# Optimization experiments

Measured on AMD Instinct MI355X. Metric: run time of the kernel, lower is better.

## Reference

```python
"""Hybrid decoder layer (Hymba-style parallel head groups) over a full causal sequence.

One trunk layer:
  h = x + W_out [ DilatedAttn(q,k,v) || S5(u) ],  with [q|k|v|u] = RMSNorm(x) W_in
  h = h + SwiGLU(RMSNorm(h))
  y = RMSNorm_final(h)
Inputs:  x (BATCH, SEQ, D_MODEL) float32, plus per-layer parameters stacked on a leading DEPTH axis.
Output:  (BATCH, SEQ, D_MODEL).
"""
import math
import jax, jax.numpy as jnp
from jax import lax

D_MODEL = 2048
BATCH = 1
SEQ = 16384
DEPTH = 1

ATTN_WIDTH = D_MODEL // 2
SSM_WIDTH = D_MODEL - ATTN_WIDTH
HEAD_DIM = 128
N_HEADS = ATTN_WIDTH // HEAD_DIM
ROT_DIM = HEAD_DIM // 4
ROPE_THETA = 500000.0
DILATED_PATTERNS = ((128, 1), (512, 4), (2048, 16))
ATT_BLOCK = 128
SSM_GROUP = 16
N_SSM_GROUPS = SSM_WIDTH // SSM_GROUP
SSM_STATE = 64
DT_MIN = 1e-3
DT_MAX = 1e-1
D_FF = -(-8 * D_MODEL // (3 * 256)) * 256
IN_WIDTH = 3 * ATTN_WIDTH + SSM_WIDTH
RMS_EPS = 1e-6


def _rmsnorm(t, g):
    tf = t.astype(jnp.float32)
    tf = tf * lax.rsqrt(jnp.mean(tf * tf, axis=-1, keepdims=True) + RMS_EPS)
    return (tf * g.astype(jnp.float32)).astype(t.dtype)


def _rotary_tables(seq):
    pos = jnp.arange(seq, dtype=jnp.float32)
    inv_freq = ROPE_THETA ** (-jnp.arange(0, ROT_DIM, 2, dtype=jnp.float32) / ROT_DIM)
    ang = pos[:, None] * inv_freq[None, :]
    return jnp.cos(ang)[None, :, None, :], jnp.sin(ang)[None, :, None, :]


def _apply_partial_rope(t, cos, sin):
    rot, rest = t[..., :ROT_DIM], t[..., ROT_DIM:]
    x1, x2 = rot[..., :ROT_DIM // 2], rot[..., ROT_DIM // 2:]
    return jnp.concatenate([x1 * cos - x2 * sin, x2 * cos + x1 * sin, rest], axis=-1)


def _dilated_band_attention(q, k, v, dilation, band):
    """Causal strided-window attention: query t attends keys t, t-d, ..., t-band*d.
    Keys are gathered by stride via the residue-class layout t = l*d + r, on which the
    pattern becomes a banded window of `band` steps; swept in ATT_BLOCK query blocks
    against (previous block | current block) keys.
    q, k, v: (B, S, H, hd) float32. Returns unnormalised output (B,S,H,hd),
    row max (B,S,H) and softmax denominator (B,S,H)."""
    b, s, h, hd = q.shape
    L = s // dilation
    nb = -(-L // ATT_BLOCK)
    pad = nb * ATT_BLOCK - L

    def to_lattice(t):
        return t.reshape(b, L, dilation, h, hd)

    ql = jnp.pad(to_lattice(q), ((0, 0), (0, pad), (0, 0), (0, 0), (0, 0)))
    kl = jnp.pad(to_lattice(k), ((0, 0), (ATT_BLOCK, pad), (0, 0), (0, 0), (0, 0)))
    vl = jnp.pad(to_lattice(v), ((0, 0), (ATT_BLOCK, pad), (0, 0), (0, 0), (0, 0)))
    qb = ql.reshape(b, nb, ATT_BLOCK, dilation, h, hd)
    kb = kl.reshape(b, nb + 1, ATT_BLOCK, dilation, h, hd)
    vb = vl.reshape(b, nb + 1, ATT_BLOCK, dilation, h, hd)
    kw = jnp.concatenate([kb[:, :-1], kb[:, 1:]], axis=2)
    vw = jnp.concatenate([vb[:, :-1], vb[:, 1:]], axis=2)

    scores = jnp.einsum('bnqrhd,bnkrhd->bnrhqk', qb, kw)
    qi = jnp.arange(ATT_BLOCK)[:, None]
    kj = jnp.arange(2 * ATT_BLOCK)[None, :]
    dist = qi - kj + ATT_BLOCK
    key_idx = jnp.arange(nb)[:, None, None] * ATT_BLOCK + kj[None] - ATT_BLOCK
    valid = (dist >= 0) & (dist <= band) & (key_idx >= 0)
    scores = jnp.where(valid[None, :, None, None], scores, -jnp.inf)
    m = jnp.max(scores, axis=-1)
    p = jnp.exp(scores - m[..., None])
    l = jnp.sum(p, axis=-1)
    o = jnp.einsum('bnrhqk,bnkrhd->bnqrhd', p, vw)

    def from_lattice(t):
        tail = t.shape[5:]
        t = t.reshape((b, nb * ATT_BLOCK, dilation, h) + tail)[:, :L]
        return t.reshape((b, s, h) + tail)

    m = jnp.moveaxis(m, -1, 2)
    l = jnp.moveaxis(l, -1, 2)
    return from_lattice(o), from_lattice(m), from_lattice(l)


def _dilated_attention_mixer(q, k, v, cos, sin):
    """LongNet mixture of dilations: every head computes all (window, dilation) patterns;
    outputs are combined weighted by their softmax denominators."""
    b, s, _ = q.shape
    split = lambda t: t.astype(jnp.float32).reshape(b, s, N_HEADS, HEAD_DIM)
    qh = _apply_partial_rope(split(q), cos, sin) * (HEAD_DIM ** -0.5)
    kh = _apply_partial_rope(split(k), cos, sin)
    vh = split(v)
    parts = [_dilated_band_attention(qh, kh, vh, dil, win // dil) for win, dil in DILATED_PATTERNS]
    m_all = jnp.max(jnp.stack([m for _, m, _ in parts], axis=0), axis=0)
    num = 0.0
    den = 0.0
    for o_i, m_i, l_i in parts:
        w_i = jnp.exp(m_i - m_all)
        num = num + w_i[..., None] * o_i
        den = den + w_i * l_i
    out = num / den[..., None]
    return out.reshape(b, s, ATTN_WIDTH).astype(q.dtype)


def _s5_mixer(u, a_re, a_im, log_dt, b_re, b_im, c_re, c_im, d_skip, w_glu, b_glu):
    """S5 MIMO diagonal SSM per channel group, ZOH discretised, associative scan over
    positions, y = Re(C h) + D u, then GELU + sigmoid-gated GLU.
    u: (B, S, SSM_WIDTH)."""
    bsz, s, _ = u.shape
    f32 = jnp.float32
    uf = u.astype(f32).reshape(bsz, s, N_SSM_GROUPS, SSM_GROUP)
    lam = lax.complex(a_re.astype(f32), a_im.astype(f32))
    dt = jnp.exp(log_dt.astype(f32))[:, None]
    a_bar = jnp.exp(lam * dt)
    b_mat = lax.complex(b_re.astype(f32), b_im.astype(f32))
    b_bar = ((a_bar - 1.0) / lam)[..., None] * b_mat
    bu = jnp.einsum('bsgp,gnp->bsgn', uf.astype(jnp.complex64), b_bar)
    a_seq = jnp.broadcast_to(a_bar, bu.shape)

    def combine(e1, e2):
        a1, x1 = e1
        a2, x2 = e2
        return a1 * a2, a2 * x1 + x2

    _, states = lax.associative_scan(combine, (a_seq, bu), axis=1)
    c_mat = lax.complex(c_re.astype(f32), c_im.astype(f32))
    y = jnp.einsum('bsgn,gpn->bsgp', states, c_mat).real + d_skip.astype(f32) * uf
    y = jax.nn.gelu(y.reshape(bsz, s, SSM_WIDTH))
    gate = jax.nn.sigmoid(y @ w_glu.astype(f32) + b_glu.astype(f32))
    return (y * gate).astype(u.dtype)


def setup_inputs(seed: int = 0) -> dict:
    key = jax.random.key(seed)
    ks = jax.random.split(key, 20)
    f32 = jnp.float32
    nrm = lambda k, shape, scale: jax.random.normal(k, shape, f32) * scale
    x = jax.random.normal(ks[0], (BATCH, SEQ, D_MODEL), f32)
    norm1_g = 1.0 + nrm(ks[1], (DEPTH, D_MODEL), 0.02)
    w_in = nrm(ks[2], (DEPTH, D_MODEL, IN_WIDTH), D_MODEL ** -0.5)
    a_re = -0.5 + nrm(ks[3], (DEPTH, N_SSM_GROUPS, SSM_STATE), 0.01)
    a_im = (math.pi * jnp.arange(SSM_STATE, dtype=f32))[None, None, :] + nrm(ks[4], (DEPTH, N_SSM_GROUPS, SSM_STATE), 0.01)
    log_dt = jax.random.uniform(ks[5], (DEPTH, N_SSM_GROUPS), f32, math.log(DT_MIN), math.log(DT_MAX))
    b_re = nrm(ks[6], (DEPTH, N_SSM_GROUPS, SSM_STATE, SSM_GROUP), (2 * SSM_GROUP) ** -0.5)
    b_im = nrm(ks[7], (DEPTH, N_SSM_GROUPS, SSM_STATE, SSM_GROUP), (2 * SSM_GROUP) ** -0.5)
    c_re = nrm(ks[8], (DEPTH, N_SSM_GROUPS, SSM_GROUP, SSM_STATE), (2 * SSM_STATE) ** -0.5)
    c_im = nrm(ks[9], (DEPTH, N_SSM_GROUPS, SSM_GROUP, SSM_STATE), (2 * SSM_STATE) ** -0.5)
    d_skip = nrm(ks[10], (DEPTH, N_SSM_GROUPS, SSM_GROUP), 1.0)
    w_glu = nrm(ks[11], (DEPTH, SSM_WIDTH, SSM_WIDTH), SSM_WIDTH ** -0.5)
    b_glu = nrm(ks[12], (DEPTH, SSM_WIDTH), 0.02)
    w_out = nrm(ks[13], (DEPTH, ATTN_WIDTH + SSM_WIDTH, D_MODEL), (ATTN_WIDTH + SSM_WIDTH) ** -0.5)
    norm2_g = 1.0 + nrm(ks[14], (DEPTH, D_MODEL), 0.02)
    w_gate = nrm(ks[15], (DEPTH, D_MODEL, D_FF), D_MODEL ** -0.5)
    w_up = nrm(ks[16], (DEPTH, D_MODEL, D_FF), D_MODEL ** -0.5)
    w_down = nrm(ks[17], (DEPTH, D_FF, D_MODEL), D_FF ** -0.5)
    final_g = 1.0 + nrm(ks[18], (D_MODEL,), 0.02)
    return {"x": x, "norm1_g": norm1_g, "w_in": w_in, "a_re": a_re, "a_im": a_im,
            "log_dt": log_dt, "b_re": b_re, "b_im": b_im, "c_re": c_re, "c_im": c_im,
            "d_skip": d_skip, "w_glu": w_glu, "b_glu": b_glu, "w_out": w_out,
            "norm2_g": norm2_g, "w_gate": w_gate, "w_up": w_up, "w_down": w_down,
            "final_g": final_g}


def reference(x, norm1_g, w_in, a_re, a_im, log_dt, b_re, b_im, c_re, c_im, d_skip,
              w_glu, b_glu, w_out, norm2_g, w_gate, w_up, w_down, final_g):
    _, s, _ = x.shape
    cos, sin = _rotary_tables(s)
    h = x
    for layer in range(DEPTH):
        hn = _rmsnorm(h, norm1_g[layer])
        proj = hn @ w_in[layer]
        q, k, v, u = jnp.split(proj, [ATTN_WIDTH, 2 * ATTN_WIDTH, 3 * ATTN_WIDTH], axis=-1)
        attn_out = _dilated_attention_mixer(q, k, v, cos, sin)
        ssm_out = _s5_mixer(u, a_re[layer], a_im[layer], log_dt[layer], b_re[layer],
                            b_im[layer], c_re[layer], c_im[layer], d_skip[layer],
                            w_glu[layer], b_glu[layer])
        h = h + jnp.concatenate([attn_out, ssm_out], axis=-1) @ w_out[layer]
        hn = _rmsnorm(h, norm2_g[layer])
        h = h + (jax.nn.silu(hn @ w_gate[layer]) * (hn @ w_up[layer])) @ w_down[layer]
    return _rmsnorm(h, final_g)
```

## Files before the change

### kernel.hip

```cpp
#include <hip/hip_runtime.h>
#include <hip/hip_cooperative_groups.h>
#include <cstdio>
#include <cstdint>
#include <cmath>
namespace cg = cooperative_groups;
#define N_LAUNCH_MODE 0
#define USE_PG8 1
#define NAIVE_S5 0
#define NAIVE_ATTN 0
namespace pg8 {
#define PG8_LAS __attribute__((address_space(3)))
typedef unsigned short bf16_t;
typedef short bf16x8 __attribute__((ext_vector_type(8)));
typedef float f32x4 __attribute__((ext_vector_type(4)));
typedef unsigned u32x4 __attribute__((ext_vector_type(4)));
constexpr int BM = 256, BK = 64, HALF = 128, HTB = HALF * BK * 2  , STAGE_BYTES = 8 * HTB, NXCD = 8, WGM = 8;

__host__ __device__ __forceinline__ int lds_byte(int r, int c) { const int st = (r >> 4) * 2 + (c >> 5), rr = r & 15, cc = c & 31, ob = rr * 64 + cc * 2; return st * 1024 + (ob ^ (((ob >> 9) & 1) << 5)); }
__host__ __device__ __forceinline__ void stage_rc(int b, int& R, int& C) { const int st = b / 1024, sb = b % 1024, swz = sb ^ (((sb >> 9) & 1) << 5); R = (st >> 1) * 16 + swz / 64; C = (st & 1) * 32 + (swz % 64) / 2; }
__host__ __device__ __forceinline__ int perm32(int rho) { const int n = rho >> 4, i = rho & 15; return 8 * (i >> 2) + 4 * n + (i & 3); }

struct Unit { int pm, pn; };
struct Gemm { const bf16_t* A; const bf16_t* Bt; int M, N, K; };

// ... 142 lines not shown
typedef unsigned u32x2 __attribute__((ext_vector_type(2)));

#ifndef N_LAUNCH_MODE
#define N_LAUNCH_MODE 0
#endif
#ifndef USE_PG8
#define USE_PG8 1
#endif
#ifndef NAIVE_ATTN
#define NAIVE_ATTN 1
#endif
#ifndef NAIVE_S5
#define NAIVE_S5 1
#endif

constexpr int S = 16384, DM = 2048, AW = 1024, HD = 128, NH = 8, DFF = 5632, INW = 4096;
constexpr int NG = 64;
constexpr float EPS = 1e-6f;
constexpr float QSCALE = 0.08838834764831845f * 1.4426950408889634f;
#ifndef H1_BF16
#define H1_BF16 1
#endif
#ifndef FUSE_NORM
#define FUSE_NORM 1
#endif
constexpr int NPHASE = FUSE_NORM ? 9 : 10;

constexpr size_t MiB = 1u << 20;
constexpr size_t WS_SS2 = 0, WS_SS3 = 65536, WS_R1 = 131072, WS_ROPEC = 1 * MiB, WS_ROPES = 2 * MiB;
constexpr size_t WS_WIN = 16 * MiB, WS_WGLU = 32 * MiB, WS_WOUT = 34 * MiB, WS_WGU = 42 * MiB, WS_WDN = 86 * MiB;
constexpr size_t WS_XB = 108 * MiB;
constexpr size_t WS_Q = 172 * MiB, WS_K = 204 * MiB, WS_V = 236 * MiB, WS_U = 268 * MiB, WS_Y = 300 * MiB, WS_CAT = 332 * MiB;
constexpr size_t WS_HH = 172 * MiB;
constexpr size_t WS_END = 396 * MiB;
constexpr int LDS_BYTES = 147456 + 64, LDS_CTL = 147456;
constexpr size_t WS_BAR = 8 * MiB;

__device__ __forceinline__ unsigned f2bf(float f) { unsigned u = __builtin_bit_cast(unsigned, f); return (u + 0x7fffu + ((u >> 16) & 1u)) >> 16; }
typedef float f32x2_t __attribute__((ext_vector_type(2))); typedef __bf16 bf16x2_t __attribute__((ext_vector_type(2)));
__device__ __forceinline__ unsigned pk2(float lo, float hi) { f32x2_t v = {lo, hi}; bf16x2_t b = __builtin_convertvector(v, bf16x2_t); return __builtin_bit_cast(unsigned, b); }
__device__ __forceinline__ float bflo(unsigned w) { return __uint_as_float(w << 16); }
__device__ __forceinline__ float bfhi(unsigned w) { return __uint_as_float(w & 0xffff0000u); }
__device__ __forceinline__ float bf2f(bf16 b) { return __uint_as_float((unsigned)b << 16); }
__device__ __forceinline__ float wave_sum(float v) {
#pragma unroll
    for (int o = 1; o < 64; o <<= 1) v += __shfl_xor(v, o);
    return v;
}
__device__ __forceinline__ float wave_max(float v) {
#pragma unroll
    for (int o = 1; o < 64; o <<= 1) v = fmaxf(v, __shfl_xor(v, o));
    return v;
}
#define WSYNC() do { asm volatile("s_waitcnt lgkmcnt(0)" ::: "memory"); __builtin_amdgcn_wave_barrier(); } while (0)

__device__ __forceinline__ float gelu_tanh(float x) {
    const float t = 0.7978845608028654f * (x + 0.044715f * x * x * x);
    const float e = __expf(2.f * t);
    const float th = 1.f - 2.f * __builtin_amdgcn_rcpf(e + 1.f);
    return 0.5f * x * (1.f + th);
}
__device__ __forceinline__ float sigmoidf_(float z) { return __builtin_amdgcn_rcpf(1.f + __expf(-z)); }

__device__ __forceinline__ int rowmap(int mode, int n) {
    if (mode == 1) {
        if (n < 2048 && (n & 127) < 32) { const int d = n & 31; const int c = (d < 16) ? (8 * (d >> 2) + (d & 3)) : (8 * ((d - 16) >> 2) + 4 + (d & 3)); return (n & ~31) + c; }
        return n;
    }
    if (mode == 2 || mode == 3) { const int q = n >> 2, ch = (q & ~3) + (((q & 1) << 1) | ((q >> 1) & 1)); return 8 * ch + (mode == 3 ? 4 : 0) + (n & 3); }
    return n;
}
__device__ __forceinline__ void conv_item(const float* __restrict__ W, int K, int N, bf16* WT, const float* __restrict__ g, int mode, LAS float* scr, int item, int lane) {
    const int nblk = N / 64, kb = item / nblk, nb = item % nblk, k0 = 64 * kb, n0 = 64 * nb;
    f32x4 v[16];
#pragma unroll
    for (int i = 0; i < 16; ++i) v[i] = __builtin_nontemporal_load((const f32x4*)(W + (size_t)(k0 + 4 * i + (lane >> 4)) * N + n0 + 4 * (lane & 15)));
#pragma unroll
    for (int i = 0; i < 16; ++i) { const int kk = 4 * i + (lane >> 4); const float sc = g ? g[k0 + kk] : 1.f; LAS float* d = scr + kk * 65 + 4 * (lane & 15);
        d[0] = v[i][0] * sc; d[1] = v[i][1] * sc; d[2] = v[i][2] * sc; d[3] = v[i][3] * sc; }
    WSYNC();
    const int c = lane & 7;
#pragma unroll
    for (int j = 0; j < 8; ++j) { const int n = (lane >> 3) + 8 * j; const LAS float* s = scr + (8 * c) * 65 + n;
        u32x4 o; o.x = pk2(s[0 * 65], s[1 * 65]); o.y = pk2(s[2 * 65], s[3 * 65]); o.z = pk2(s[4 * 65], s[5 * 65]); o.w = pk2(s[6 * 65], s[7 * 65]);
        *(u32x4*)(WT + (size_t)rowmap(mode, n0 + n) * K + k0 + 8 * c) = o; }
    WSYNC();
}

struct F1 {
    static constexpr bool HAS_SS = false;
    struct Pre { float r; f32x4 cs, sn; };
    const float* r1; const float* rc; const float* rs; bf16 *Q, *K, *V, *U; float* ss;
    __device__ __forceinline__ void load(int row, int col, Pre& p) const {
        p.r = r1[row];
        const int reg = col >> 10, c = col & 1023;
        if (reg < 2 && (c & 127) < 32) { const int a = (c & 31) >> 3; p.cs = *(const f32x4*)(rc + (size_t)row * 16 + 4 * a); p.sn = *(const f32x4*)(rs + (size_t)row * 16 + 4 * a); }
    }
    __device__ __forceinline__ float apply(int row, int col, float (&v)[8], const Pre& p) const {
        const float r = p.r;
#pragma unroll
        for (int i = 0; i < 8; ++i) v[i] *= r;
        const int reg = col >> 10, c = col & 1023;
        bf16* dst;
        if (reg < 2) {
            if ((c & 127) < 32) {
#pragma unroll
// ... 88 lines not shown
struct F0 {
    static constexpr bool HAS_SS = false;
    struct Pre { float s; };
    float* sink; float* ss;
    __device__ __forceinline__ void load(int, int, Pre& p) const { p.s = 0.f; }
    __device__ __forceinline__ float apply(int row, int col, float (&v)[8], const Pre&) const {
        const float t = (v[0] + v[1]) + (v[2] + v[3]) + (v[4] + v[5]) + (v[6] + v[7]);
        if (t == 1234567.125f) sink[0] = t;
        return 0.f;
    }
};

template <class F> struct EpiChunk {
    static constexpr bool PERM = true, AFTER_DRAIN = false;
    F f;
    __device__ __forceinline__ void operator()(const pg8::f32x4 (&acc)[2][2][4][2], const pg8::Unit& u, int wr, int wc, int fr, int fq) const {
        const int row0 = u.pm * 256 + wr * 64 + fr, col0 = u.pn * 256 + wc * 32 + 8 * fq;
        typename F::Pre pa[2], pb[2];
        f.load(row0, col0, pa[0]); f.load(row0, col0 + 128, pa[1]);
#pragma unroll
        for (int g = 0; g < 8; ++g) {
            const int ai = g >> 2, m = g & 3, row = row0 + ai * 128 + m * 16;
            if (g < 7) { const int row2 = row0 + ((g + 1) >> 2) * 128 + ((g + 1) & 3) * 16;
                if (g & 1) { f.load(row2, col0, pa[0]); f.load(row2, col0 + 128, pa[1]); } else { f.load(row2, col0, pb[0]); f.load(row2, col0 + 128, pb[1]); } }
            float ss = 0.f;
#pragma unroll
            for (int bj = 0; bj < 2; ++bj) {
                float v[8] = {acc[ai][bj][m][0][0], acc[ai][bj][m][0][1], acc[ai][bj][m][0][2], acc[ai][bj][m][0][3], acc[ai][bj][m][1][0], acc[ai][bj][m][1][1], acc[ai][bj][m][1][2], acc[ai][bj][m][1][3]};
                ss += f.apply(row, col0 + bj * 128, v, (g & 1) ? pb[bj] : pa[bj]);
            }
            if (F::HAS_SS) { ss += __shfl_xor(ss, 16); ss += __shfl_xor(ss, 32); if (fq == 0) atomicAdd(f.ss + row, ss); }
        }
    }
};

struct EpiSwiGLU {
    static constexpr bool PERM = true, AFTER_DRAIN = false;
    const float* ss2; bf16* HH;
    __device__ __forceinline__ void operator()(const pg8::f32x4 (&acc)[2][2][4][2], const pg8::Unit& u, int wr, int wc, int fr, int fq) const {
        const int row0 = u.pm * 256 + wr * 64 + fr, col0 = u.pn * 256 + wc * 32 + 8 * fq;
        float rs[8];
#pragma unroll
        for (int g = 0; g < 8; ++g) rs[g] = ss2[row0 + (g >> 2) * 128 + (g & 3) * 16];
#pragma unroll
        for (int g = 0; g < 8; ++g) rs[g] = rsqrtf(rs[g] * (1.f / 2048.f) + EPS);
        const int sg = ((fq & 1) << 1) | (fq >> 1);
        const bool up = fq >= 2;
#pragma unroll
        for (int ai = 0; ai < 2; ++ai)
#pragma unroll
            for (int mp = 0; mp < 2; ++mp) {
                const int rowA = row0 + ai * 128 + (2 * mp) * 16, rowB = rowA + 16;
                const float rA = rs[ai * 4 + 2 * mp], rB = rs[ai * 4 + 2 * mp + 1];
#pragma unroll
                for (int bj = 0; bj < 2; ++bj) {
                    const int ch = (col0 + bj * 128) >> 3, hc = 4 * ((ch & ~3) + sg);
                    float oa[4], ob[4];
#pragma unroll
                    for (int i = 0; i < 4; ++i) {
                        const float ga = acc[ai][bj][2 * mp][0][i] * rA, ua = acc[ai][bj][2 * mp][1][i] * rA; oa[i] = ga * sigmoidf_(ga) * ua;
                        const float gb = acc[ai][bj][2 * mp + 1][0][i] * rB, ub = acc[ai][bj][2 * mp + 1][1][i] * rB; ob[i] = gb * sigmoidf_(gb) * ub;
                    }
                    unsigned ax = pk2(oa[0], oa[1]), ay = pk2(oa[2], oa[3]), bx = pk2(ob[0], ob[1]), by = pk2(ob[2], ob[3]);
                    { auto rx = __builtin_amdgcn_permlane32_swap(ax, bx, false, false); ax = rx[0]; bx = rx[1]; }
                    { auto ry = __builtin_amdgcn_permlane32_swap(ay, by, false, false); ay = ry[0]; by = ry[1]; }
                    u32x4 o = {ax, ay, bx, by};
                    *(u32x4*)(HH + (size_t)(up ? rowB : rowA) * DFF + (up ? hc - 4 : hc)) = o;
                }
            }
    }
};

constexpr size_t WS_CNT = 9 * MiB;
struct PanelOrder : pg8::StaticOrder {
    __device__ __forceinline__ bool next(int i, pg8::Unit& u) const { const long L = (long)i * G + c; if (L >= nwg) return false; const int xcd = (int)(L & 7), off = (int)(L >> 3); u.pm = xcd * 8 + (off >> 3); u.pn = off & 7; return true; }
};
struct EpiDownNorm {
    static constexpr bool PERM = true, AFTER_DRAIN = false;
    const float* H1; const bf16* HB; float* out; float* ss; unsigned* cnt; const float* fg;
    __device__ __forceinline__ void operator()(const pg8::f32x4 (&acc)[2][2][4][2], const pg8::Unit& u, int wr, int wc, int fr, int fq) const {
        const int row0 = u.pm * 256 + wr * 64 + fr, col0 = u.pn * 256 + wc * 32 + 8 * fq;
        f32x4 h[2][2][4][2];
#pragma unroll
        for (int ai = 0; ai < 2; ++ai)
#pragma unroll
            for (int bj = 0; bj < 2; ++bj)
#pragma unroll
                for (int m = 0; m < 4; ++m) { h[ai][bj][m][0] = acc[ai][bj][m][0]; h[ai][bj][m][1] = acc[ai][bj][m][1]; }
        f32x4 pa[2][2], pb[2][2];
#if H1_BF16
#define EDN_LOAD(P, row) do { const bf16* s_ = HB + (size_t)(row) * 2048 + col0; const u32x4 w0_ = *(const u32x4*)s_, w1_ = *(const u32x4*)(s_ + 128); \
        P[0][0] = (f32x4){bflo(w0_.x), bfhi(w0_.x), bflo(w0_.y), bfhi(w0_.y)}; P[0][1] = (f32x4){bflo(w0_.z), bfhi(w0_.z), bflo(w0_.w), bfhi(w0_.w)}; \
        P[1][0] = (f32x4){bflo(w1_.x), bfhi(w1_.x), bflo(w1_.y), bfhi(w1_.y)}; P[1][1] = (f32x4){bflo(w1_.z), bfhi(w1_.z), bflo(w1_.w), bfhi(w1_.w)}; } while (0)
#else
#define EDN_LOAD(P, row) do { const float* s_ = H1 + (size_t)(row) * 2048 + col0; P[0][0] = *(const f32x4*)s_; P[0][1] = *(const f32x4*)(s_ + 4); P[1][0] = *(const f32x4*)(s_ + 128); P[1][1] = *(const f32x4*)(s_ + 132); } while (0)
#endif
        EDN_LOAD(pa, row0);
#pragma unroll
        for (int g = 0; g < 8; ++g) {
            const int ai = g >> 2, m = g & 3, row = row0 + ai * 128 + m * 16;
            if (g < 7) { const int row2 = row0 + ((g + 1) >> 2) * 128 + ((g + 1) & 3) * 16; if (g & 1) EDN_LOAD(pa, row2); else EDN_LOAD(pb, row2); }
            float s = 0.f;
#pragma unroll
            for (int bj = 0; bj < 2; ++bj)
#pragma unroll
                for (int n = 0; n < 2; ++n) { const f32x4 hv = h[ai][bj][m][n] + ((g & 1) ? pb[bj][n] : pa[bj][n]); h[ai][bj][m][n] = hv; s += (hv[0] * hv[0] + hv[1] * hv[1]) + (hv[2] * hv[2] + hv[3] * hv[3]); }
            s += __shfl_xor(s, 16); s += __shfl_xor(s, 32);
            if (fq == 0) atomicAdd(ss + row, s);
        }
#undef EDN_LOAD
        asm volatile("s_waitcnt vmcnt(0)" ::: "memory");
        unsigned* cw = cnt + 64 * u.pm;
        if ((threadIdx.x & 63) == 0) __hip_atomic_fetch_add(cw, 1u, __ATOMIC_RELAXED, __HIP_MEMORY_SCOPE_AGENT);
        f32x4 gv[2][2];
// ... 262 lines not shown
        o.x = pk2(zi[0], zi[1]); o.y = pk2(zi[2], zi[3]); o.z = pk2(zi[4], zi[5]); o.w = pk2(zi[6], zi[7]); *(u32x4*)d1 = o;
        o.x = pk2(zi[8], zi[9]); o.y = pk2(zi[10], zi[11]); o.z = pk2(zi[12], zi[13]); o.w = pk2(zi[14], zi[15]); *(u32x4*)(d1 + 8) = o;
    }
#pragma unroll
    for (int p = 0; p < 16; ++p) {
        const float cre = c_re[(size_t)(g * 16 + p) * 64 + n], cim = c_im[(size_t)(g * 16 + p) * 64 + n];
        bf16* d = WC + ((size_t)g * 512 + tau * 16 + p) * 128;
        d[n] = (bf16)f2bf(cre * w1r - cim * w1i); d[64 + n] = (bf16)f2bf(-(cre * w1i + cim * w1r));
        zs[2048 + p * 64 + n] = cre; zs[3072 + p * 64 + n] = cim;
    }
    WSYNC();
    {
        const int p = lane >> 2, q0 = 4 * (lane & 3);
        const LAS float* crp = zs + 2048 + p * 64; const LAS float* cip = zs + 3072 + p * 64;
        float acc[4] = {0.f, 0.f, 0.f, 0.f};
#pragma unroll 8
        for (int m = 0; m < 64; ++m) {
            const float cre = crp[m], cim = cip[m];
            const f32x4 vr = *(const LAS f32x4*)(zs + m * 16 + q0), vi = *(const LAS f32x4*)(zs + 1024 + m * 16 + q0);
#pragma unroll
            for (int i = 0; i < 4; ++i) acc[i] += cre * vr[i] - cim * vi[i];
        }
        u32x2 o; o.x = pk2(acc[0], acc[1]); o.y = pk2(acc[2], acc[3]);
        *(u32x2*)(MLAG + ((size_t)g * 32 + tau) * 256 + p * 16 + q0) = o;
    }
    WSYNC();
}

__device__ __forceinline__ void s5_state_item(const bf16* __restrict__ WST, const bf16* __restrict__ U, float* SC, int item, int lane) {
    const int half = item & 1, g = item >> 5, ct = (item >> 1) & 15, r = lane & 31, h = lane >> 5, c = ct * 32 + r;
    f32x16 acc[2];
#pragma unroll
    for (int i = 0; i < 2; ++i)
#pragma unroll
        for (int e = 0; e < 16; ++e) acc[i][e] = 0.f;
    const bf16* ub = U + ((size_t)g * S + (size_t)c * 32) * 16 + 8 * h;
    const bf16* wb = WST + ((size_t)g * 128 + 64 * half + r) * 512 + 8 * h;
#pragma unroll 8
    for (int ks = 0; ks < 32; ++ks) {
        const bf16x8 b = *(const bf16x8*)(ub + ks * 16);
#pragma unroll
        for (int rt = 0; rt < 2; ++rt) { const bf16x8 av = *(const bf16x8*)(wb + (size_t)rt * 32 * 512 + ks * 16); acc[rt] = __builtin_amdgcn_mfma_f32_32x32x16_bf16(av, b, acc[rt], 0, 0, 0); }
    }
    float* o = SC + ((size_t)g * SNC + c) * 128 + 64 * half;
#pragma unroll
    for (int rt = 0; rt < 2; ++rt)
#pragma unroll
        for (int eg = 0; eg < 4; ++eg) { f32x4 v = {acc[rt][4 * eg], acc[rt][4 * eg + 1], acc[rt][4 * eg + 2], acc[rt][4 * eg + 3]}; *(f32x4*)(o + 32 * rt + 8 * eg + 4 * h) = v; }
}

__device__ __forceinline__ void s5_state_block(LAS unsigned char* lds, const bf16* __restrict__ WST, const bf16* __restrict__ U, float* SC, int vb, int tid, int wave, int lane) {
    constexpr int WROW = 1040;
    const int g = vb >> 2;
    __syncthreads();
    { const u32x4* src = (const u32x4*)(WST + (size_t)g * 128 * 512);
      u32x4 tmp[16];
#pragma unroll
      for (int i = 0; i < 16; ++i) tmp[i] = src[tid + 512 * i];
#pragma unroll
      for (int i = 0; i < 16; ++i) { const int chunk = tid + 512 * i, row = chunk >> 6, ch = chunk & 63; *(LAS u32x4*)(lds + row * WROW + ch * 16) = tmp[i]; } }
    __syncthreads();
    const int half = wave & 1, ct = 4 * (vb & 3) + (wave >> 1), r = lane & 31, h = lane >> 5, c = ct * 32 + r;
    f32x16 acc[2];
#pragma unroll
    for (int i = 0; i < 2; ++i)
#pragma unroll
        for (int e = 0; e < 16; ++e) acc[i][e] = 0.f;
    const bf16* ub = U + ((size_t)g * S + (size_t)c * 32) * 16 + 8 * h;
    const LAS unsigned char* wl = lds + (64 * half + r) * WROW + h * 16;
    bf16x8 bfr[32];
#pragma unroll
    for (int ks = 0; ks < 32; ++ks) bfr[ks] = *(const bf16x8*)(ub + ks * 16);
#pragma unroll
    for (int ks = 0; ks < 32; ++ks) {
#pragma unroll
        for (int rt = 0; rt < 2; ++rt) { const bf16x8 av = *(const LAS bf16x8*)(wl + rt * 32 * WROW + ks * 32); acc[rt] = __builtin_amdgcn_mfma_f32_32x32x16_bf16(av, bfr[ks], acc[rt], 0, 0, 0); }
    }
    float* o = SC + ((size_t)g * SNC + c) * 128 + 64 * half;
#pragma unroll
    for (int rt = 0; rt < 2; ++rt)
#pragma unroll
        for (int eg = 0; eg < 4; ++eg) { f32x4 v = {acc[rt][4 * eg], acc[rt][4 * eg + 1], acc[rt][4 * eg + 2], acc[rt][4 * eg + 3]}; *(f32x4*)(o + 32 * rt + 8 * eg + 4 * h) = v; }
}

__device__ __forceinline__ void s5_state_block2(LAS unsigned char* lds, const bf16* __restrict__ WST, const bf16* __restrict__ U, float* SC, int vb, int tid, int wave, int lane) {
    constexpr int PR = 528, UOFF2 = 128 * PR;
    const int g = vb >> 2, ct0 = 4 * (vb & 3);
    const int half = wave & 1, ctl = wave >> 1, r = lane & 31, h = lane >> 5;
    f32x16 acc[2];
#pragma unroll
    for (int i = 0; i < 2; ++i)
#pragma unroll
        for (int e = 0; e < 16; ++e) acc[i][e] = 0.f;
    const LAS unsigned char* wl = lds + (64 * half + r) * PR + h * 16;
    const LAS unsigned char* ul = lds + UOFF2 + (ctl * 32 + r) * PR + h * 16;
#pragma unroll 1
    for (int kh = 0; kh < 2; ++kh) {
        u32x4 tw[8], tu[8];
#pragma unroll
        for (int i = 0; i < 8; ++i) { const int idx = tid + 512 * i, row = idx >> 5, pc = idx & 31;
            tw[i] = *(const u32x4*)(WST + ((size_t)g * 128 + row) * 512 + kh * 256 + pc * 8);
            tu[i] = *(const u32x4*)(U + ((size_t)g * S + (size_t)(ct0 * 32 + row) * 32 + kh * 16) * 16 + pc * 8); }
        __syncthreads();
#pragma unroll
        for (int i = 0; i < 8; ++i) { const int idx = tid + 512 * i, row = idx >> 5, pc = idx & 31;
            *(LAS u32x4*)(lds + row * PR + pc * 16) = tw[i]; *(LAS u32x4*)(lds + UOFF2 + row * PR + pc * 16) = tu[i]; }
        __syncthreads();
#pragma unroll
        for (int ksl = 0; ksl < 16; ++ksl) {
            const bf16x8 bv = *(const LAS bf16x8*)(ul + 32 * ksl);
#pragma unroll
            for (int rt = 0; rt < 2; ++rt) { const bf16x8 av = *(const LAS bf16x8*)(wl + rt * 32 * PR + 32 * ksl); acc[rt] = __builtin_amdgcn_mfma_f32_32x32x16_bf16(av, bv, acc[rt], 0, 0, 0); }
        }
    }
    const int c = (ct0 + ctl) * 32 + r;
    float* o = SC + ((size_t)g * SNC + c) * 128 + 64 * half;
#pragma unroll
    for (int rt = 0; rt < 2; ++rt)
#pragma unroll
        for (int eg = 0; eg < 4; ++eg) { f32x4 v = {acc[rt][4 * eg], acc[rt][4 * eg + 1], acc[rt][4 * eg + 2], acc[rt][4 * eg + 3]}; *(f32x4*)(o + 32 * rt + 8 * eg + 4 * h) = v; }
}

__device__ __forceinline__ void s5_scan_block(LAS unsigned char* lds, const Args& a, const float* __restrict__ SC, bf16* HP, int g, int wave, int lane) {
    const int n = lane;
    const float are = a.in[3][g * 64 + n], aim = a.in[4][g * 64 + n], dt = expf(a.in[5][g]);
    const float eT = expf(are * dt * (float)ST), atr = eT * cosf(aim * dt * (float)ST), ati = eT * sinf(aim * dt * (float)ST);
    const float eS = expf(are * dt * (float)(ST * 64)), asr = eS * cosf(aim * dt * (float)(ST * 64)), asi = eS * sinf(aim * dt * (float)(ST * 64));
    const int c0 = wave * 64;
    const float* sc = SC + ((size_t)g * SNC + c0) * 128; bf16* hp = HP + ((size_t)g * SNC + c0) * 128;
    LAS float* ex = (LAS float*)lds;
    float sr0[16], si0[16];
#define S5_LOAD(SR, SI, cb) do { _Pragma("unroll") for (int i = 0; i < 16; ++i) { SR[i] = sc[(size_t)((cb) + i) * 128 + n]; SI[i] = sc[(size_t)((cb) + i) * 128 + 64 + n]; } } while (0)
#define S5_ACC(SR, SI) do { _Pragma("unroll") for (int i = 0; i < 16; ++i) { const float nhr = atr * hr - ati * hi + SR[i], nhi = atr * hi + ati * hr + SI[i]; hr = nhr; hi = nhi; } } while (0)
#define S5_STEP(SR, SI, cb) do { _Pragma("unroll") for (int i = 0; i < 16; ++i) { \
        hp[(size_t)((cb) + i) * 128 + n] = (bf16)f2bf(hr); hp[(size_t)((cb) + i) * 128 + 64 + n] = (bf16)f2bf(hi); \
        const float nhr = atr * hr - ati * hi + SR[i], nhi = atr * hi + ati * hr + SI[i]; hr = nhr; hi = nhi; } } while (0)
    float hr = 0.f, hi = 0.f;
    for (int cb = 0; cb < 64; cb += 16) { S5_LOAD(sr0, si0, cb); S5_ACC(sr0, si0); }
    __syncthreads();
    ex[wave * 128 + n] = hr; ex[wave * 128 + 64 + n] = hi;
    __syncthreads();
    hr = 0.f; hi = 0.f;
    for (int w = 0; w < wave; ++w) { const float er = ex[w * 128 + n], ei = ex[w * 128 + 64 + n]; const float nhr = asr * hr - asi * hi + er, nhi = asr * hi + asi * hr + ei; hr = nhr; hi = nhi; }
    for (int cb = 0; cb < 64; cb += 16) { S5_LOAD(sr0, si0, cb); S5_STEP(sr0, si0, cb); }
#undef S5_LOAD
#undef S5_ACC
#undef S5_STEP
}

__device__ __forceinline__ void s5_out_block(LAS unsigned char* lds, const bf16* __restrict__ MLAG, const bf16* __restrict__ WC, const bf16* __restrict__ HP, const bf16* __restrict__ U,
                                             const float* __restrict__ d_skip, bf16* Y, int vb, int tid, int wave, int lane) {
    const int g = vb >> 2, ct = 4 * (vb & 3) + (wave >> 1), half = wave & 1;
    __syncthreads();
    { const u32x4* src = (const u32x4*)(MLAG + (size_t)g * 8192); LAS u32x4* dst = (LAS u32x4*)lds; dst[tid] = src[tid]; dst[tid + 512] = src[tid + 512]; }
    __syncthreads();
    const int r = lane & 31, h = lane >> 5, c = ct * 32 + r, rj = r >> 4, rp = r & 15;
    const bf16* ub = U + ((size_t)g * S + (size_t)c * 32) * 16 + 8 * h;
    const bf16* hpb = HP + ((size_t)g * SNC + c) * 128 + 8 * h;
    bf16x8 hp[8];
#pragma unroll
    for (int ks = 0; ks < 8; ++ks) hp[ks] = *(const bf16x8*)(hpb + 16 * ks);
    const LAS unsigned char* ml = lds + rp * 32 + h * 16;
    for (int pass = 0; pass < 2; ++pass) {
        const int jg = half ? (1 + pass) : (3 * pass);
        f32x16 acc[4];
#pragma unroll
        for (int i = 0; i < 4; ++i)
#pragma unroll
            for (int e = 0; e < 16; ++e) acc[i][e] = 0.f;
#pragma unroll
        for (int jl = 0; jl < 4; ++jl) {
            const bf16* wcb = WC + ((size_t)g * 512 + (4 * jg + jl) * 32 + r) * 128 + 8 * h;
#pragma unroll
            for (int ks = 0; ks < 8; ++ks) { const bf16x8 av = *(const bf16x8*)(wcb + 16 * ks); acc[jl] = __builtin_amdgcn_mfma_f32_32x32x16_bf16(av, hp[ks], acc[jl], 0, 0, 0); }
        }
        const int nkb = jg + 1;
        bf16x8 bA[8], bB[8];
#define S5_BLOAD(BF, kb) do { _Pragma("unroll") for (int q_ = 0; q_ < 8; ++q_) BF[q_] = *(const bf16x8*)(ub + ((kb) * 8 + q_) * 16); } while (0)
#define S5_BMMA(BF, kb) do { _Pragma("unroll") for (int q_ = 0; q_ < 8; ++q_) { const int ks = (kb) * 8 + q_; \
            _Pragma("unroll") for (int jl = 0; jl < 4; ++jl) { const int jj = 4 * jg + jl; \
                if (2 * jj + 1 - ks >= 0) { const int tau = 2 * jj + rj - ks; const int tc = tau < 0 ? 0 : tau; \
                    bf16x8 av = *(const LAS bf16x8*)(ml + tc * 512); if (tau < 0) av = (bf16x8){0, 0, 0, 0, 0, 0, 0, 0}; \
                    acc[jl] = __builtin_amdgcn_mfma_f32_32x32x16_bf16(av, BF[q_], acc[jl], 0, 0, 0); } } } } while (0)
        S5_BLOAD(bA, 0);
        for (int kb = 0; kb < nkb; kb += 2) {
            if (kb + 1 < nkb) S5_BLOAD(bB, kb + 1);
            S5_BMMA(bA, kb);
            if (kb + 1 < nkb) {
                if (kb + 2 < nkb) S5_BLOAD(bA, kb + 2);
                S5_BMMA(bB, kb + 1);
            }
        }
#undef S5_BLOAD
#undef S5_BMMA
#pragma unroll
        for (int jl = 0; jl < 4; ++jl)
#pragma unroll
            for (int eg = 0; eg < 4; ++eg) {
                const int j = 2 * (4 * jg + jl) + (eg >> 1), p0 = 8 * (eg & 1) + 4 * h, t = c * 32 + j;
                const u32x2 uw = *(const u32x2*)(U + ((size_t)g * S + t) * 16 + p0);
                const f32x4 d = *(const f32x4*)(d_skip + g * 16 + p0);
                const float y0 = gelu_tanh(acc[jl][4 * eg + 0] + d[0] * bflo(uw.x)), y1 = gelu_tanh(acc[jl][4 * eg + 1] + d[1] * bfhi(uw.x));
                const float y2 = gelu_tanh(acc[jl][4 * eg + 2] + d[2] * bflo(uw.y)), y3 = gelu_tanh(acc[jl][4 * eg + 3] + d[3] * bfhi(uw.y));
                u32x2 o; o.x = pk2(y0, y1); o.y = pk2(y2, y3);
                *(u32x2*)(Y + (size_t)t * 1024 + g * 16 + p0) = o;
            }
    }
}

__device__ __forceinline__ void s5_out_block2(LAS unsigned char* lds, const bf16* __restrict__ MLAG, const bf16* __restrict__ WC, const bf16* __restrict__ HP, const bf16* __restrict__ U,
                                              const float* __restrict__ d_skip, bf16* Y, int vb, int tid, int wave, int lane) {
    constexpr int UOFF = 16384, UROW = 1040, HOFF = UOFF + 32 * UROW, HROW = 272;
    const int g = vb >> 2;
    const int r = lane & 31, h = lane >> 5, rj = r >> 4, rp = r & 15;
    __syncthreads();
    { const u32x4* src = (const u32x4*)(MLAG + (size_t)g * 8192); LAS u32x4* dst = (LAS u32x4*)lds; dst[tid] = src[tid]; dst[tid + 512] = src[tid + 512]; }
    const LAS unsigned char* ml = lds + rp * 32 + h * 16;
    const LAS unsigned char* ul = lds + UOFF + r * UROW + h * 16;
    const LAS unsigned char* hl = lds + HOFF + r * HROW + h * 16;
    const f32x4 dA = *(const f32x4*)(d_skip + g * 16 + 4 * h), dB = *(const f32x4*)(d_skip + g * 16 + 8 + 4 * h);
    bf16x8 wc[2][8];
#pragma unroll
    for (int q = 0; q < 2; ++q) { const int jj = q ? 15 - wave : wave; const bf16* wcb = WC + ((size_t)g * 512 + jj * 32 + r) * 128 + 8 * h;
#pragma unroll
        for (int ks = 0; ks < 8; ++ks) wc[q][ks] = *(const bf16x8*)(wcb + 16 * ks); }
    for (int it = 0; it < 4; ++it) {
        const int ct = 4 * (vb & 3) + it;
        __syncthreads();
        { const u32x4* us = (const u32x4*)(U + ((size_t)g * S + (size_t)ct * 1024) * 16);
#pragma unroll
          for (int i = 0; i < 4; ++i) { const int idx = tid + 512 * i; *(LAS u32x4*)(lds + UOFF + (idx >> 6) * UROW + (idx & 63) * 16) = us[idx]; }
          const u32x4* hs = (const u32x4*)(HP + ((size_t)g * SNC + ct * 32) * 128);
          *(LAS u32x4*)(lds + HOFF + (tid >> 4) * HROW + (tid & 15) * 16) = hs[tid]; }
        __syncthreads();
#pragma unroll
        for (int q = 0; q < 2; ++q) {
            const int jj = q ? 15 - wave : wave;
            f32x16 acc;
#pragma unroll
            for (int e = 0; e < 16; ++e) acc[e] = 0.f;
#pragma unroll
            for (int ks = 0; ks < 8; ++ks) { const bf16x8 bv = *(const LAS bf16x8*)(hl + 32 * ks); acc = __builtin_amdgcn_mfma_f32_32x32x16_bf16(wc[q][ks], bv, acc, 0, 0, 0); }
            const int kend = 2 * jj + 2;
#pragma unroll 2
            for (int ks = 0; ks < kend; ++ks) {
                const bf16x8 bv = *(const LAS bf16x8*)(ul + 32 * ks);
                const int tau = 2 * jj + rj - ks; const int tc = tau < 0 ? 0 : tau;
                bf16x8 av = *(const LAS bf16x8*)(ml + tc * 512); if (tau < 0) av = (bf16x8){0, 0, 0, 0, 0, 0, 0, 0};
                acc = __builtin_amdgcn_mfma_f32_32x32x16_bf16(av, bv, acc, 0, 0, 0);
            }
            const int c = ct * 32 + r;
#pragma unroll
            for (int ep = 0; ep < 2; ++ep) {
                const int j = 2 * jj + ep, t = c * 32 + j;
                unsigned pk[2][2];
#pragma unroll
                for (int q2 = 0; q2 < 2; ++q2) {
                    const int eg = 2 * ep + q2, p0 = 8 * q2 + 4 * h;
                    const u32x2 uw = *(const LAS u32x2*)(lds + UOFF + r * UROW + j * 32 + p0 * 2);
                    const f32x4 d = q2 ? dB : dA;
                    const float y0 = gelu_tanh(acc[4 * eg + 0] + d[0] * bflo(uw.x)), y1 = gelu_tanh(acc[4 * eg + 1] + d[1] * bfhi(uw.x));
                    const float y2 = gelu_tanh(acc[4 * eg + 2] + d[2] * bflo(uw.y)), y3 = gelu_tanh(acc[4 * eg + 3] + d[3] * bfhi(uw.y));
                    pk[q2][0] = pk2(y0, y1); pk[q2][1] = pk2(y2, y3);
                }
                { auto rx = __builtin_amdgcn_permlane32_swap(pk[0][0], pk[1][0], false, false); pk[0][0] = rx[0]; pk[1][0] = rx[1]; }
                { auto ry = __builtin_amdgcn_permlane32_swap(pk[0][1], pk[1][1], false, false); pk[0][1] = ry[0]; pk[1][1] = ry[1]; }
                u32x4 o = {pk[0][0], pk[0][1], pk[1][0], pk[1][1]};
                *(u32x4*)(Y + (size_t)t * 1024 + g * 16 + 8 * h) = o;
            }
        }
    }
}

constexpr size_t WS_PM = 5 * MiB, WS_END3 = 500 * MiB;
__device__ __forceinline__ bf16* po_base(unsigned char* ws, int pat) { return (bf16*)(ws + (pat < 2 ? 436 * MiB + (size_t)pat * 32 * MiB : WS_Y)); }
constexpr int VROW = 320;
typedef short v4i16_t __attribute__((ext_vector_type(4)));
typedef short s16x4 __attribute__((ext_vector_type(4)));
__device__ __forceinline__ unsigned cvtpk_s(float lo, float hi) { return pk2(lo, hi); }
__device__ __forceinline__ s16x4 vtr(const LAS unsigned char* p) { return __builtin_bit_cast(s16x4, __builtin_amdgcn_ds_read_tr16_b64_v4i16((LAS v4i16_t*)p)); }

constexpr int KROW = 272;
struct AttnItem { int pat, hh, d, res, lq0; };
__device__ __forceinline__ AttnItem attn_decode(int item) {
    AttnItem I; I.pat = item >> 9; const int rem = item & 511, x = rem >> 3, shift = 2 * I.pat, nsb = 64 >> shift;
    I.hh = rem & 7; I.d = 1 << shift; I.res = x >> (6 - shift); I.lq0 = (x & (nsb - 1)) * 256; return I;
}
__device__ __forceinline__ AttnItem attn_item_xcd(int b, int k) {
    const int xcd = b & 7, lc = b >> 3;
    int j, t;
    if (k < 4) { j = k; t = lc; } else { j = (lc >> 4) + 2 * (k - 4); t = 32 + (lc & 15); }
    const int p = xcd * 4 + j, hh = p & 7, region = p >> 3;
    AttnItem I; I.hh = hh;
    if (t < 16)      { I.pat = 0; I.d = 1;  I.res = 0;             I.lq0 = (16 * region + t) * 256; }
    else if (t < 32) { I.pat = 1; I.d = 4;  I.res = (t - 16) >> 2; I.lq0 = (4 * region + ((t - 16) & 3)) * 256; }
    else             { I.pat = 2; I.d = 16; I.res = t - 32;        I.lq0 = region * 256; }
    return I;
}
__device__ __forceinline__ void attn_phase(LAS unsigned char* lds, const bf16* __restrict__ Q, const bf16* __restrict__ Kb, const bf16* __restrict__ Vb, unsigned char* ws, float* PM, int tid, int wave, int lane) {
    const int r = lane & 31, h = lane >> 5;
    const bool xl = (gridDim.x == 256);
    const int nit = xl ? 6 : ((1536 - (int)blockIdx.x + (int)gridDim.x - 1) / (int)gridDim.x);
    if (nit <= 0) return;
    int it = 0;
    AttnItem I = xl ? attn_item_xcd((int)blockIdx.x, 0) : attn_decode((int)blockIdx.x);
    u32x4 stg[12]; bf16x8 qf[8];
#define ATT_STAGE_LOAD(SRC, IT) do { _Pragma("unroll") for (int i_ = 0; i_ < 12; ++i_) { const int chunk_ = tid + 512 * i_, rr_ = chunk_ >> 4, ch_ = chunk_ & 15, lv_ = (IT).lq0 - 128 + rr_; \
        u32x4 val_ = {0u, 0u, 0u, 0u}; if (lv_ >= 0) val_ = *(const u32x4*)((SRC) + ((size_t)lv_ * (IT).d + (IT).res) * 1024 + (IT).hh * 128 + ch_ * 8); stg[i_] = val_; } } while (0)
#define ATT_STAGE_WRITE(ROWB) do { _Pragma("unroll") for (int i_ = 0; i_ < 12; ++i_) { const int chunk_ = tid + 512 * i_, rr_ = chunk_ >> 4, ch_ = chunk_ & 15; *(LAS u32x4*)(lds + rr_ * (ROWB) + ch_ * 16) = stg[i_]; } } while (0)
#define ATT_QLOAD(IT) do { const size_t qp_ = (size_t)((IT).lq0 + 32 * wave + r) * (IT).d + (IT).res; const bf16* q_ = Q + qp_ * 1024 + (IT).hh * 128 + 8 * h; \
        _Pragma("unroll") for (int s_ = 0; s_ < 8; ++s_) qf[s_] = *(const bf16x8*)(q_ + 16 * s_); } while (0)
    ATT_STAGE_LOAD(Kb, I); ATT_QLOAD(I);
    for (;;) {
        __syncthreads();
        ATT_STAGE_WRITE(KROW);
        __syncthreads();
        ATT_STAGE_LOAD(Vb, I);
        f32x16 sacc[5];
        const LAS unsigned char* kb = lds + (32 * wave + r) * KROW + h * 16;
        const int lkw = I.lq0 - 128 + 32 * wave;
#pragma unroll
        for (int i = 0; i < 5; ++i) {
#pragma unroll
            for (int e = 0; e < 16; ++e) sacc[i][e] = 0.f;
#pragma unroll
            for (int s = 0; s < 8; ++s) { const bf16x8 kf = *(const LAS bf16x8*)(kb + (32 * i) * KROW + 32 * s); sacc[i] = __builtin_amdgcn_mfma_f32_32x32x16_bf16(kf, qf[s], sacc[i], 0, 0, 0); }
        }
#pragma unroll
        for (int e = 0; e < 16; ++e) { const int kv = (e & 3) + 8 * (e >> 2) + 4 * h; if (kv < r) sacc[0][e] = -INFINITY; if (kv > r) sacc[4][e] = -INFINITY; }
#pragma unroll
        for (int i = 0; i < 4; ++i) if (lkw + 32 * i < 0) {
#pragma unroll
            for (int e = 0; e < 16; ++e) sacc[i][e] = -INFINITY;
        }
        float m = sacc[4][0];
#pragma unroll
        for (int i = 0; i < 5; ++i)
#pragma unroll
            for (int e = 0; e < 16; ++e) m = fmaxf(m, sacc[i][e]);
        { auto rr = __builtin_amdgcn_permlane32_swap(__float_as_uint(m), __float_as_uint(m), false, false); m = fmaxf(__uint_as_float(rr[0]), __uint_as_float(rr[1])); }
        float l = 0.f; u32x4 pw[5][2];
#pragma unroll
        for (int i = 0; i < 5; ++i) {
#pragma unroll
            for (int e = 0; e < 16; ++e) { sacc[i][e] = __builtin_amdgcn_exp2f(sacc[i][e] - m); l += sacc[i][e]; }
#pragma unroll
            for (int s2 = 0; s2 < 2; ++s2) { pw[i][s2].x = pk2(sacc[i][8 * s2], sacc[i][8 * s2 + 1]); pw[i][s2].y = pk2(sacc[i][8 * s2 + 2], sacc[i][8 * s2 + 3]); pw[i][s2].z = pk2(sacc[i][8 * s2 + 4], sacc[i][8 * s2 + 5]); pw[i][s2].w = pk2(sacc[i][8 * s2 + 6], sacc[i][8 * s2 + 7]); }
        }
        { auto rr = __builtin_amdgcn_permlane32_swap(__float_as_uint(l), __float_as_uint(l), false, false); l = __uint_as_float(rr[0]) + __uint_as_float(rr[1]); }
        __syncthreads();
        ATT_STAGE_WRITE(VROW);
        __syncthreads();
        const AttnItem C = I;
        const int nxt = it + 1; const bool more = nxt < nit;
        if (more) { I = xl ? attn_item_xcd((int)blockIdx.x, nxt) : attn_decode((int)blockIdx.x + nxt * (int)gridDim.x); ATT_STAGE_LOAD(Kb, I); ATT_QLOAD(I); }
        f32x16 oacc[4];
#pragma unroll
        for (int i = 0; i < 4; ++i)
#pragma unroll
            for (int e = 0; e < 16; ++e) oacc[i][e] = 0.f;
        const LAS unsigned char* vbase = lds + (32 * wave + 4 * h + ((lane & 15) >> 2)) * VROW + (16 * ((lane >> 4) & 1) + 4 * (lane & 3)) * 2;
#pragma unroll
        for (int i = 0; i < 5; ++i)
#pragma unroll
            for (int s2 = 0; s2 < 2; ++s2)
#pragma unroll
                for (int db = 0; db < 4; ++db) {
                    const s16x4 lo = vtr(vbase + (32 * i + 16 * s2) * VROW + db * 64), hi = vtr(vbase + (32 * i + 16 * s2 + 8) * VROW + db * 64);
                    const bf16x8 av = {lo[0], lo[1], lo[2], lo[3], hi[0], hi[1], hi[2], hi[3]};
                    oacc[db] = __builtin_amdgcn_mfma_f32_32x32x16_bf16(av, __builtin_bit_cast(bf16x8, pw[i][s2]), oacc[db], 0, 0, 0);
                }
        const float inv = 1.f / l;
        const size_t qpos = (size_t)(C.lq0 + 32 * wave + r) * C.d + C.res;
        unsigned char* po = (unsigned char*)(po_base(ws, C.pat) + qpos * 1024 + C.hh * 128) + (h ? 16 : 0);
#pragma unroll
        for (int db = 0; db < 4; ++db)
#pragma unroll
            for (int ep = 0; ep < 2; ++ep) {
                const int e0 = 2 * ep, e1 = 2 * ep + 1;
                unsigned ax = pk2(oacc[db][4 * e0] * inv, oacc[db][4 * e0 + 1] * inv), ay = pk2(oacc[db][4 * e0 + 2] * inv, oacc[db][4 * e0 + 3] * inv);
                unsigned bx = pk2(oacc[db][4 * e1] * inv, oacc[db][4 * e1 + 1] * inv), by = pk2(oacc[db][4 * e1 + 2] * inv, oacc[db][4 * e1 + 3] * inv);
                { auto rx = __builtin_amdgcn_permlane32_swap(ax, bx, false, false); ax = rx[0]; bx = rx[1]; }
                { auto ry = __builtin_amdgcn_permlane32_swap(ay, by, false, false); ay = ry[0]; by = ry[1]; }
                u32x4 o = {ax, ay, bx, by};
                *(u32x4*)(po + 16 * (4 * db + e0)) = o;
            }
        if (h == 0) { f32x2_t ml = {m, l}; *(f32x2_t*)(PM + (((size_t)C.pat * S + qpos) * 8 + C.hh) * 2) = ml; }
        if (!more) break;
        it = nxt;
    }
#undef ATT_STAGE_LOAD
#undef ATT_STAGE_WRITE
#undef ATT_QLOAD
}

__device__ __forceinline__ void attn_combine(unsigned char* ws, const float* __restrict__ PM, bf16* CAT, int gtid, int gthreads, int iend = S * 128) {
    for (int idx = gtid; idx < iend; idx += gthreads) {
        const int t = idx >> 7, c = (idx & 127) * 8, hh = c >> 7;
        float mm[3], ll[3];
#pragma unroll
        for (int p = 0; p < 3; ++p) { const f32x2_t ml = *(const f32x2_t*)(PM + (((size_t)p * S + t) * 8 + hh) * 2); mm[p] = ml[0]; ll[p] = ml[1]; }
        const float ma = fmaxf(mm[0], fmaxf(mm[1], mm[2]));
        float w[3], den = 0.f;
#pragma unroll
        for (int p = 0; p < 3; ++p) { w[p] = exp2f(mm[p] - ma) * ll[p]; den += w[p]; }
        const float inv = 1.f / den;
        float o[8] = {0.f, 0.f, 0.f, 0.f, 0.f, 0.f, 0.f, 0.f};
#pragma unroll
// ... 224 lines not shown
```

Measured before the change: 1.529 ms.

## Use lightweight LDS barriers, cheaper SwiGLU epilogue math, drop XCD attention scheduling

Replaces __syncthreads in the S5 and attention phases with a custom barrier that waits only on LDS counters before s_barrier. This avoids waiting on outstanding global loads at each barrier. The SwiGLU epilogue folds the RMS scale into a single post-multiply and uses exp2/rcp intrinsics directly. The XCD-aware attention work assignment for 256-block grids is removed in favour of plain strided decode, which may hurt L2 locality. The custom barrier relies on global loads never feeding LDS before the barrier, which holds here because the staged values are held in registers.

```diff
diff --git a/kernel.hip b/kernel.hip
--- a/kernel.hip
+++ b/kernel.hip
@@ -218,6 +218,7 @@
     for (int o = 1; o < 64; o <<= 1) v = fmaxf(v, __shfl_xor(v, o));
     return v;
 }
+#define LBAR() do { asm volatile("s_waitcnt lgkmcnt(0)" ::: "memory"); __builtin_amdgcn_s_barrier(); asm volatile("" ::: "memory"); } while (0)
 #define WSYNC() do { asm volatile("s_waitcnt lgkmcnt(0)" ::: "memory"); __builtin_amdgcn_wave_barrier(); } while (0)
 
 __device__ __forceinline__ float gelu_tanh(float x) {
@@ -412,14 +413,17 @@
             for (int mp = 0; mp < 2; ++mp) {
                 const int rowA = row0 + ai * 128 + (2 * mp) * 16, rowB = rowA + 16;
                 const float rA = rs[ai * 4 + 2 * mp], rB = rs[ai * 4 + 2 * mp + 1];
+                const float rA2 = rA * rA, rB2 = rB * rB, rAl = rA * -1.4426950408889634f, rBl = rB * -1.4426950408889634f;
 #pragma unroll
                 for (int bj = 0; bj < 2; ++bj) {
                     const int ch = (col0 + bj * 128) >> 3, hc = 4 * ((ch & ~3) + sg);
                     float oa[4], ob[4];
 #pragma unroll
                     for (int i = 0; i < 4; ++i) {
-                        const float ga = acc[ai][bj][2 * mp][0][i] * rA, ua = acc[ai][bj][2 * mp][1][i] * rA; oa[i] = ga * sigmoidf_(ga) * ua;
-                        const float gb = acc[ai][bj][2 * mp + 1][0][i] * rB, ub = acc[ai][bj][2 * mp + 1][1][i] * rB; ob[i] = gb * sigmoidf_(gb) * ub;
+                        const float ga = acc[ai][bj][2 * mp][0][i], ua = acc[ai][bj][2 * mp][1][i];
+                        oa[i] = (ga * ua) * (rA2 * __builtin_amdgcn_rcpf(1.f + __builtin_amdgcn_exp2f(ga * rAl)));
+                        const float gb = acc[ai][bj][2 * mp + 1][0][i], ub = acc[ai][bj][2 * mp + 1][1][i];
+                        ob[i] = (gb * ub) * (rB2 * __builtin_amdgcn_rcpf(1.f + __builtin_amdgcn_exp2f(gb * rBl)));
                     }
                     unsigned ax = pk2(oa[0], oa[1]), ay = pk2(oa[2], oa[3]), bx = pk2(ob[0], ob[1]), by = pk2(ob[2], ob[3]);
                     { auto rx = __builtin_amdgcn_permlane32_swap(ax, bx, false, false); ax = rx[0]; bx = rx[1]; }
@@ -788,14 +792,14 @@
 __device__ __forceinline__ void s5_state_block(LAS unsigned char* lds, const bf16* __restrict__ WST, const bf16* __restrict__ U, float* SC, int vb, int tid, int wave, int lane) {
     constexpr int WROW = 1040;
     const int g = vb >> 2;
-    __syncthreads();
+    LBAR();
     { const u32x4* src = (const u32x4*)(WST + (size_t)g * 128 * 512);
       u32x4 tmp[16];
 #pragma unroll
       for (int i = 0; i < 16; ++i) tmp[i] = src[tid + 512 * i];
 #pragma unroll
       for (int i = 0; i < 16; ++i) { const int chunk = tid + 512 * i, row = chunk >> 6, ch = chunk & 63; *(LAS u32x4*)(lds + row * WROW + ch * 16) = tmp[i]; } }
-    __syncthreads();
+    LBAR();
     const int half = wave & 1, ct = 4 * (vb & 3) + (wave >> 1), r = lane & 31, h = lane >> 5, c = ct * 32 + r;
     f32x16 acc[2];
 #pragma unroll
@@ -873,9 +877,9 @@
         const float nhr = atr * hr - ati * hi + SR[i], nhi = atr * hi + ati * hr + SI[i]; hr = nhr; hi = nhi; } } while (0)
     float hr = 0.f, hi = 0.f;
     for (int cb = 0; cb < 64; cb += 16) { S5_LOAD(sr0, si0, cb); S5_ACC(sr0, si0); }
-    __syncthreads();
+    LBAR();
     ex[wave * 128 + n] = hr; ex[wave * 128 + 64 + n] = hi;
-    __syncthreads();
+    LBAR();
     hr = 0.f; hi = 0.f;
     for (int w = 0; w < wave; ++w) { const float er = ex[w * 128 + n], ei = ex[w * 128 + 64 + n]; const float nhr = asr * hr - asi * hi + er, nhi = asr * hi + asi * hr + ei; hr = nhr; hi = nhi; }
     for (int cb = 0; cb < 64; cb += 16) { S5_LOAD(sr0, si0, cb); S5_STEP(sr0, si0, cb); }
@@ -949,7 +953,7 @@
     constexpr int UOFF = 16384, UROW = 1040, HOFF = UOFF + 32 * UROW, HROW = 272;
     const int g = vb >> 2;
     const int r = lane & 31, h = lane >> 5, rj = r >> 4, rp = r & 15;
-    __syncthreads();
+    LBAR();
     { const u32x4* src = (const u32x4*)(MLAG + (size_t)g * 8192); LAS u32x4* dst = (LAS u32x4*)lds; dst[tid] = src[tid]; dst[tid + 512] = src[tid + 512]; }
     const LAS unsigned char* ml = lds + rp * 32 + h * 16;
     const LAS unsigned char* ul = lds + UOFF + r * UROW + h * 16;
@@ -962,13 +966,13 @@
         for (int ks = 0; ks < 8; ++ks) wc[q][ks] = *(const bf16x8*)(wcb + 16 * ks); }
     for (int it = 0; it < 4; ++it) {
         const int ct = 4 * (vb & 3) + it;
-        __syncthreads();
+        LBAR();
         { const u32x4* us = (const u32x4*)(U + ((size_t)g * S + (size_t)ct * 1024) * 16);
 #pragma unroll
           for (int i = 0; i < 4; ++i) { const int idx = tid + 512 * i; *(LAS u32x4*)(lds + UOFF + (idx >> 6) * UROW + (idx & 63) * 16) = us[idx]; }
           const u32x4* hs = (const u32x4*)(HP + ((size_t)g * SNC + ct * 32) * 128);
           *(LAS u32x4*)(lds + HOFF + (tid >> 4) * HROW + (tid & 15) * 16) = hs[tid]; }
-        __syncthreads();
+        LBAR();
 #pragma unroll
         for (int q = 0; q < 2; ++q) {
             const int jj = q ? 15 - wave : wave;
@@ -1022,24 +1026,11 @@
     AttnItem I; I.pat = item >> 9; const int rem = item & 511, x = rem >> 3, shift = 2 * I.pat, nsb = 64 >> shift;
     I.hh = rem & 7; I.d = 1 << shift; I.res = x >> (6 - shift); I.lq0 = (x & (nsb - 1)) * 256; return I;
 }
-__device__ __forceinline__ AttnItem attn_item_xcd(int b, int k) {
-    const int xcd = b & 7, lc = b >> 3;
-    int j, t;
-    if (k < 4) { j = k; t = lc; } else { j = (lc >> 4) + 2 * (k - 4); t = 32 + (lc & 15); }
-    const int p = xcd * 4 + j, hh = p & 7, region = p >> 3;
-    AttnItem I; I.hh = hh;
-    if (t < 16)      { I.pat = 0; I.d = 1;  I.res = 0;             I.lq0 = (16 * region + t) * 256; }
-    else if (t < 32) { I.pat = 1; I.d = 4;  I.res = (t - 16) >> 2; I.lq0 = (4 * region + ((t - 16) & 3)) * 256; }
-    else             { I.pat = 2; I.d = 16; I.res = t - 32;        I.lq0 = region * 256; }
-    return I;
-}
 __device__ __forceinline__ void attn_phase(LAS unsigned char* lds, const bf16* __restrict__ Q, const bf16* __restrict__ Kb, const bf16* __restrict__ Vb, unsigned char* ws, float* PM, int tid, int wave, int lane) {
     const int r = lane & 31, h = lane >> 5;
-    const bool xl = (gridDim.x == 256);
-    const int nit = xl ? 6 : ((1536 - (int)blockIdx.x + (int)gridDim.x - 1) / (int)gridDim.x);
-    if (nit <= 0) return;
-    int it = 0;
-    AttnItem I = xl ? attn_item_xcd((int)blockIdx.x, 0) : attn_decode((int)blockIdx.x);
+    int it = blockIdx.x;
+    if (it >= 1536) return;
+    AttnItem I = attn_decode(it);
     u32x4 stg[12]; bf16x8 qf[8];
 #define ATT_STAGE_LOAD(SRC, IT) do { _Pragma("unroll") for (int i_ = 0; i_ < 12; ++i_) { const int chunk_ = tid + 512 * i_, rr_ = chunk_ >> 4, ch_ = chunk_ & 15, lv_ = (IT).lq0 - 128 + rr_; \
         u32x4 val_ = {0u, 0u, 0u, 0u}; if (lv_ >= 0) val_ = *(const u32x4*)((SRC) + ((size_t)lv_ * (IT).d + (IT).res) * 1024 + (IT).hh * 128 + ch_ * 8); stg[i_] = val_; } } while (0)
@@ -1048,9 +1039,9 @@
         _Pragma("unroll") for (int s_ = 0; s_ < 8; ++s_) qf[s_] = *(const bf16x8*)(q_ + 16 * s_); } while (0)
     ATT_STAGE_LOAD(Kb, I); ATT_QLOAD(I);
     for (;;) {
-        __syncthreads();
+        LBAR();
         ATT_STAGE_WRITE(KROW);
-        __syncthreads();
+        LBAR();
         ATT_STAGE_LOAD(Vb, I);
         f32x16 sacc[5];
         const LAS unsigned char* kb = lds + (32 * wave + r) * KROW + h * 16;
@@ -1084,12 +1075,12 @@
             for (int s2 = 0; s2 < 2; ++s2) { pw[i][s2].x = pk2(sacc[i][8 * s2], sacc[i][8 * s2 + 1]); pw[i][s2].y = pk2(sacc[i][8 * s2 + 2], sacc[i][8 * s2 + 3]); pw[i][s2].z = pk2(sacc[i][8 * s2 + 4], sacc[i][8 * s2 + 5]); pw[i][s2].w = pk2(sacc[i][8 * s2 + 6], sacc[i][8 * s2 + 7]); }
         }
         { auto rr = __builtin_amdgcn_permlane32_swap(__float_as_uint(l), __float_as_uint(l), false, false); l = __uint_as_float(rr[0]) + __uint_as_float(rr[1]); }
-        __syncthreads();
+        LBAR();
         ATT_STAGE_WRITE(VROW);
-        __syncthreads();
+        LBAR();
         const AttnItem C = I;
-        const int nxt = it + 1; const bool more = nxt < nit;
-        if (more) { I = xl ? attn_item_xcd((int)blockIdx.x, nxt) : attn_decode((int)blockIdx.x + nxt * (int)gridDim.x); ATT_STAGE_LOAD(Kb, I); ATT_QLOAD(I); }
+        const int nxt = it + (int)gridDim.x; const bool more = nxt < 1536;
+        if (more) { I = attn_decode(nxt); ATT_STAGE_LOAD(Kb, I); ATT_QLOAD(I); }
         f32x16 oacc[4];
 #pragma unroll
         for (int i = 0; i < 4; ++i)
```

Result: no change. 1.526 ms (median of 2 runs) (-0.2%).
